# Kernel tuning notes

Hardware: AMD Instinct MI355X
Metric: run time of the kernel (lower is better)

The kernel has to match this reference:

```python
"""One inference step (DEPTH layers) of a hybrid decoder with Hymba-style parallel head groups.

Each layer:
  xn = RMSNorm(x)
  [q | k | v | u | gv] = xn @ w_in                       (one combined input projection)
  head group A (8 heads, 512 wide): sliding-window (128) grouped-query attention
      (8 q heads / 2 kv heads, head_dim 64), QK RMS-norm, rotary (theta 1e4, full head dim),
      learned per-head attention sinks, computed in banded 128-query blocks
  head group B (8 channel groups, 512 wide): chunked causal spatial gating unit
      out = gelu(u) * (tril(W_s[h]) @ norm(gelu(gv)) + b_s[h]) over 128-position chunks
  h = x + concat(RMSNorm(A), RMSNorm(B)) @ w_out         (one output projection)
  y = h + PEER(RMSNorm(h))  (128^2 single-neuron experts, 8 product-key heads, top-16)

Inputs:
  x_prompt (BATCH, SEQ, D_MODEL)           positions 0..SEQ-1
  x_sample (DEC_BATCH, DEC_SEQ, D_MODEL)   positions PAST_LEN..PAST_LEN+DEC_SEQ-1
  cache_k, cache_v (DEPTH, DEC_BATCH, WINDOW, KV_HEADS, HEAD_DIM): last WINDOW rotated/normed
      keys and values of each running sequence (positions PAST_LEN-WINDOW..PAST_LEN-1)
  weights with a leading DEPTH axis.
Outputs (tuple):
  y_prompt (BATCH, SEQ, D_MODEL)
  y_sample (DEC_BATCH, DEC_SEQ, D_MODEL)
  new_k_prompt, new_v_prompt (DEPTH, BATCH, WINDOW, KV_HEADS, HEAD_DIM)
  new_k_sample, new_v_sample (DEPTH, DEC_BATCH, WINDOW, KV_HEADS, HEAD_DIM)
  new_gm_v_sample (DEPTH, DEC_BATCH, DEC_SEQ, GM_HEADS, GM_HEAD_DIM): spatial-gate v rows of the
      new chunk started at PAST_LEN
"""
import jax, jax.numpy as jnp
from jax import lax

D_MODEL = 1024
BATCH = 1
SEQ = 16384
DEPTH = 1
DEC_BATCH = 128
DEC_SEQ = 1
PAST_LEN = 16384

HEAD_DIM = 64
ATTN_HEADS = 8
KV_HEADS = 2
GQA_GROUP = ATTN_HEADS // KV_HEADS
WINDOW = 128
ROPE_THETA = 10000.0
GM_HEADS = 8
GM_HEAD_DIM = 64
CHUNK = 128
ATTN_WIDTH = ATTN_HEADS * HEAD_DIM
KV_WIDTH = KV_HEADS * HEAD_DIM
GM_WIDTH = GM_HEADS * GM_HEAD_DIM
D_MIX = ATTN_WIDTH + GM_WIDTH
D_IN = ATTN_WIDTH + 2 * KV_WIDTH + 2 * GM_WIDTH
SPLITS = (ATTN_WIDTH, ATTN_WIDTH + KV_WIDTH, ATTN_WIDTH + 2 * KV_WIDTH, ATTN_WIDTH + 2 * KV_WIDTH + GM_WIDTH)
PEER_HEADS = 8
N_KEYS = 128
N_EXPERTS = N_KEYS * N_KEYS
D_KEY = 256
HALF_KEY = D_KEY // 2
TOPK = 16
PEER_BLOCK = 128
EPS = 1e-6
NEG_INF = -1e30


def rms_norm(x, w):
    xf = x.astype(jnp.float32)
    y = xf * lax.rsqrt(jnp.mean(xf * xf, axis=-1, keepdims=True) + EPS)
    return (y * w.astype(jnp.float32)).astype(x.dtype)


def rope(x, pos):
    half = HEAD_DIM // 2
    inv = ROPE_THETA ** (-jnp.arange(half, dtype=jnp.float32) / half)
    ang = pos.astype(jnp.float32)[:, None] * inv[None, :]
    cos = jnp.cos(ang)[:, None, :]
    sin = jnp.sin(ang)[:, None, :]
    xf = x.astype(jnp.float32)
    x1, x2 = xf[..., :half], xf[..., half:]
    return jnp.concatenate([x1 * cos - x2 * sin, x2 * cos + x1 * sin], axis=-1).astype(x.dtype)


def mixer_inputs(xn, pos, w_in, q_norm_w, k_norm_w, gm_v_norm_w):
    B, S = xn.shape[:2]
    q, k, v, u, gv = jnp.split(xn @ w_in, SPLITS, axis=-1)
    q = rope(rms_norm(q.reshape(B, S, ATTN_HEADS, HEAD_DIM), q_norm_w), pos)
    k = rope(rms_norm(k.reshape(B, S, KV_HEADS, HEAD_DIM), k_norm_w), pos)
    v = v.reshape(B, S, KV_HEADS, HEAD_DIM)
    u = jax.nn.gelu(u, approximate=False)
    gv = rms_norm(jax.nn.gelu(gv, approximate=False).reshape(B, S, GM_HEADS, GM_HEAD_DIM), gm_v_norm_w)
    return q, k, v, u, gv


def sink_attention(q, k, v, sinks, mask):
    B, N, Q = q.shape[:3]
    qg = q.reshape(B, N, Q, KV_HEADS, GQA_GROUP, HEAD_DIM).astype(jnp.float32)
    s = jnp.einsum('bnqkgd,bnlkd->bnkgql', qg, k.astype(jnp.float32)) * (HEAD_DIM ** -0.5)
    s = jnp.where(mask[None, :, None, None], s, NEG_INF)
    sink = sinks.astype(jnp.float32).reshape(KV_HEADS, GQA_GROUP)[None, None, :, :, None, None]
    m = jnp.maximum(jnp.max(s, axis=-1, keepdims=True), sink)
    p = jnp.exp(s - m)
    denom = jnp.sum(p, axis=-1, keepdims=True) + jnp.exp(sink - m)
    o = jnp.einsum('bnkgql,bnlkd->bnqkgd', p / denom, v.astype(jnp.float32))
    return o.reshape(B, N, Q, ATTN_WIDTH).astype(q.dtype)


def spatial_gate(u, gv_chunks, w_spatial, b_spatial):
    C = gv_chunks.shape[2]
    w = jnp.tril(w_spatial[:, :C, :C])
    mixed = jnp.einsum('hts,bnshd->bnthd', w, gv_chunks) + b_spatial[:, :C].T[:, :, None]
    return u * mixed.reshape(u.shape)


def merge_heads(attn, gm, out_norm_w, w_out):
    a = rms_norm(attn, out_norm_w[:ATTN_WIDTH])
    g = rms_norm(gm, out_norm_w[ATTN_WIDTH:])
    return jnp.concatenate([a, g], axis=-1) @ w_out


def peer_tokens(xn, w_query, sub_keys, expert_u, expert_v):
    n = xn.shape[0]
    q = (xn @ w_query).reshape(n, PEER_HEADS, 2, HALF_KEY).astype(jnp.float32)
    s = jnp.einsum('nhpc,hpkc->nhpk', q, sub_keys.astype(jnp.float32))
    s_top, i_top = lax.top_k(s, TOPK)
    cand = (s_top[:, :, 0, :, None] + s_top[:, :, 1, None, :]).reshape(n, PEER_HEADS, TOPK * TOPK)
    best, idx = lax.top_k(cand, TOPK)
    i1 = jnp.take_along_axis(i_top[:, :, 0], idx // TOPK, axis=-1)
    i2 = jnp.take_along_axis(i_top[:, :, 1], idx % TOPK, axis=-1)
    expert = i1 * N_KEYS + i2
    g = jax.nn.softmax(best, axis=-1)
    act = jax.nn.gelu(jnp.einsum('nhkd,nd->nhk', expert_u[expert], xn).astype(jnp.float32), approximate=False)
    return jnp.einsum('nhk,nhkd->nd', (g * act).astype(xn.dtype), expert_v[expert])


def peer(xn, w_query, sub_keys, expert_u, expert_v):
    shp = xn.shape
    flat = xn.reshape(-1, D_MODEL)
    n = flat.shape[0]
    nb = -(-n // PEER_BLOCK)
    flat = jnp.pad(flat, ((0, nb * PEER_BLOCK - n), (0, 0)))
    out = lax.map(lambda blk: peer_tokens(blk, w_query, sub_keys, expert_u, expert_v),
                  flat.reshape(nb, PEER_BLOCK, D_MODEL))
    return out.reshape(-1, D_MODEL)[:n].reshape(shp)


def setup_inputs(seed: int = 0) -> dict:
    key = jax.random.key(seed)
    ks = jax.random.split(key, 20)
    f32 = jnp.float32
    nrm = lambda k, shape, scale: (scale * jax.random.normal(k, shape)).astype(f32)
    gain = lambda k, shape: (1.0 + 0.01 * jax.random.normal(k, shape)).astype(f32)
    return {
        "x_prompt": nrm(ks[0], (BATCH, SEQ, D_MODEL), 1.0),
        "x_sample": nrm(ks[1], (DEC_BATCH, DEC_SEQ, D_MODEL), 1.0),
        "cache_k": nrm(ks[2], (DEPTH, DEC_BATCH, WINDOW, KV_HEADS, HEAD_DIM), 1.0),
        "cache_v": nrm(ks[3], (DEPTH, DEC_BATCH, WINDOW, KV_HEADS, HEAD_DIM), 1.0),
        "norm_mix_w": gain(ks[4], (DEPTH, D_MODEL)),
        "w_in": nrm(ks[5], (DEPTH, D_MODEL, D_IN), D_MODEL ** -0.5),
        "q_norm_w": gain(ks[6], (DEPTH, HEAD_DIM)),
        "k_norm_w": gain(ks[7], (DEPTH, HEAD_DIM)),
        "sinks": nrm(ks[8], (DEPTH, ATTN_HEADS), 0.5),
        "gm_v_norm_w": gain(ks[9], (DEPTH, GM_HEADS, GM_HEAD_DIM)),
        "w_spatial": nrm(ks[10], (DEPTH, GM_HEADS, CHUNK, CHUNK), CHUNK ** -0.5),
        "b_spatial": (1.0 + 0.1 * jax.random.normal(ks[11], (DEPTH, GM_HEADS, CHUNK))).astype(f32),
        "out_norm_w": gain(ks[12], (DEPTH, D_MIX)),
        "w_out": nrm(ks[13], (DEPTH, D_MIX, D_MODEL), D_MIX ** -0.5),
        "norm_ffn_w": gain(ks[14], (DEPTH, D_MODEL)),
        "w_query": nrm(ks[15], (DEPTH, D_MODEL, PEER_HEADS * D_KEY), D_MODEL ** -0.5),
        "sub_keys": nrm(ks[16], (DEPTH, PEER_HEADS, 2, N_KEYS, HALF_KEY), HALF_KEY ** -0.5),
        "expert_u": nrm(ks[17], (DEPTH, N_EXPERTS, D_MODEL), D_MODEL ** -0.5),
        "expert_v": nrm(ks[18], (DEPTH, N_EXPERTS, D_MODEL), D_MODEL ** -0.5),
    }


def reference(x_prompt, x_sample, cache_k, cache_v, norm_mix_w, w_in, q_norm_w, k_norm_w, sinks,
              gm_v_norm_w, w_spatial, b_spatial, out_norm_w, w_out, norm_ffn_w, w_query, sub_keys,
              expert_u, expert_v):
    pos_p = jnp.arange(SEQ, dtype=jnp.int32)
    pos_s = PAST_LEN + jnp.arange(DEC_SEQ, dtype=jnp.int32)
    nb = SEQ // WINDOW
    qi = jnp.arange(WINDOW)[:, None]
    kj = jnp.arange(2 * WINDOW)[None, :]
    diff = qi + WINDOW - kj
    band = (diff >= 0) & (diff < WINDOW)
    mask_p = band[None] & ((jnp.arange(nb)[:, None, None] > 0) | (kj[None] >= WINDOW))
    si = jnp.arange(DEC_SEQ)[:, None]
    sj = jnp.arange(WINDOW + DEC_SEQ)[None, :]
    sdiff = si + WINDOW - sj
    mask_s = ((sdiff >= 0) & (sdiff < WINDOW))[None]

    h_p, h_s = x_prompt, x_sample
    nk_p, nv_p, nk_s, nv_s, ngv_s = [], [], [], [], []
    for layer in range(DEPTH):
        xn = rms_norm(h_p, norm_mix_w[layer])
        q, k, v, u, gv = mixer_inputs(xn, pos_p, w_in[layer], q_norm_w[layer], k_norm_w[layer], gm_v_norm_w[layer])
        kb = k.reshape(BATCH, nb, WINDOW, KV_HEADS, HEAD_DIM)
        vb = v.reshape(BATCH, nb, WINDOW, KV_HEADS, HEAD_DIM)
        pad_blk = ((0, 0), (1, 0), (0, 0), (0, 0), (0, 0))
        k_band = jnp.concatenate([jnp.pad(kb[:, :-1], pad_blk), kb], axis=2)
        v_band = jnp.concatenate([jnp.pad(vb[:, :-1], pad_blk), vb], axis=2)
        attn = sink_attention(q.reshape(BATCH, nb, WINDOW, ATTN_HEADS, HEAD_DIM), k_band, v_band,
                              sinks[layer], mask_p).reshape(BATCH, SEQ, ATTN_WIDTH)
        gm = spatial_gate(u, gv.reshape(BATCH, SEQ // CHUNK, CHUNK, GM_HEADS, GM_HEAD_DIM),
                          w_spatial[layer], b_spatial[layer])
        h_p = h_p + merge_heads(attn, gm, out_norm_w[layer], w_out[layer])
        h_p = h_p + peer(rms_norm(h_p, norm_ffn_w[layer]), w_query[layer], sub_keys[layer], expert_u[layer], expert_v[layer])
        nk_p.append(k[:, -WINDOW:])
        nv_p.append(v[:, -WINDOW:])
        xn = rms_norm(h_s, norm_mix_w[layer])
        q, k, v, u, gv = mixer_inputs(xn, pos_s, w_in[layer], q_norm_w[layer], k_norm_w[layer], gm_v_norm_w[layer])
        k_all = jnp.concatenate([cache_k[layer].astype(k.dtype), k], axis=1)
        v_all = jnp.concatenate([cache_v[layer].astype(v.dtype), v], axis=1)
        attn = sink_attention(q[:, None], k_all[:, None], v_all[:, None], sinks[layer],
                              mask_s).reshape(DEC_BATCH, DEC_SEQ, ATTN_WIDTH)
        gm = spatial_gate(u, gv[:, None], w_spatial[layer], b_spatial[layer])
        h_s = h_s + merge_heads(attn, gm, out_norm_w[layer], w_out[layer])
        h_s = h_s + peer(rms_norm(h_s, norm_ffn_w[layer]), w_query[layer], sub_keys[layer], expert_u[layer], expert_v[layer])
        nk_s.append(k_all[:, -WINDOW:])
        nv_s.append(v_all[:, -WINDOW:])
        ngv_s.append(gv)
    return (h_p, h_s, jnp.stack(nk_p), jnp.stack(nv_p), jnp.stack(nk_s), jnp.stack(nv_s), jnp.stack(ngv_s))
```

## Files before the change

kernel.hip:

```cpp
#include <hip/hip_runtime.h>
#include <hip/hip_cooperative_groups.h>
#include <cstdio>
#include <cstdint>
namespace pg8 {
#define PG8_LAS __attribute__((address_space(3)))
typedef unsigned short bf16_t;
typedef short bf16x8 __attribute__((ext_vector_type(8)));
typedef float f32x4 __attribute__((ext_vector_type(4)));
typedef unsigned u32x4 __attribute__((ext_vector_type(4)));
constexpr int BM = 256, BK = 64, HALF = 128, HTB = HALF * BK * 2  , STAGE_BYTES = 8 * HTB, NXCD = 8, WGM = 8;

__host__ __device__ __forceinline__ int lds_byte(int r, int c) { const int st = (r >> 4) * 2 + (c >> 5), rr = r & 15, cc = c & 31, ob = rr * 64 + cc * 2; return st * 1024 + (ob ^ (((ob >> 9) & 1) << 5)); }
__host__ __device__ __forceinline__ void stage_rc(int b, int& R, int& C) { const int st = b / 1024, sb = b % 1024, swz = sb ^ (((sb >> 9) & 1) << 5); R = (st >> 1) * 16 + swz / 64; C = (st & 1) * 32 + (swz % 64) / 2; }
__host__ __device__ __forceinline__ int perm32(int rho) { const int n = rho >> 4, i = rho & 15; return 8 * (i >> 2) + 4 * n + (i & 3); }

struct Unit { int pm, pn; };
struct Gemm { const bf16_t* A; const bf16_t* Bt; int M, N, K; };

struct StaticOrder {
    int nM, nN, nwg, G, c;
    __host__ __device__ void init(int M, int N, int G_, int c_) { nM = M / BM; nN = N / BM; nwg = nM * nN; G = G_; c = c_; }
    __host__ __device__ bool next(int i, Unit& u) const {
        const long L = (long)i * G + c; if (L >= nwg) return false;
        int wgid = (int)L; { const int q = nwg / NXCD, r = nwg % NXCD, xcd = wgid % NXCD, off = wgid / NXCD; wgid = (xcd < r ? xcd * (q + 1) : r * (q + 1) + (xcd - r) * q) + off; }
// ... 104 lines not shown
            PG8_WAIT_V(6); PG8_BAR; PG8_MMA(1, 1, At, B1); PG8_BAR;
            }
        }
        if constexpr (ALIGN_EPI) { if (wr == 0) PG8_BAR; }
        if constexpr (!Epi::AFTER_DRAIN) { E(acc, cur, wr, wc, fr, fq); S.done(cur); }
        if (!has_next) break;
#pragma unroll
        for (int a = 0; a < 2; ++a)
#pragma unroll
            for (int b = 0; b < 2; ++b)
#pragma unroll
                for (int m = 0; m < 4; ++m)
#pragma unroll
                    for (int n = 0; n < 2; ++n) acc[a][b][m][n] = (f32x4){0.f, 0.f, 0.f, 0.f};
        cur = nxt; cA = nA; cB = nB; ++ui;
        if constexpr (ALIGN_EPI) { if (wr == 1) PG8_BAR; }
    }
    PG8_WAIT_V(0);
    if constexpr (!ALIGN_EPI) { if (wr == 0) PG8_BAR; }
    PG8_BAR;
    if constexpr (Epi::AFTER_DRAIN) { E.fused(acc, cur, wr, wc, fr, fq, lds, wid, lane); S.done(cur); }
#undef PG8_SA
#undef PG8_SB
#undef PG8_STAGE
#undef PG8_LDA
#undef PG8_LDB
#undef PG8_MMA
#undef PG8_WAIT_V
#undef PG8_WAIT_L
#undef PG8_BAR
#undef PG8_SCHED
}
}

constexpr int DM = 1024, SEQ = 16384, NSMP = 128, MTOK = SEQ + NSMP  , MP = 16640  ;
constexpr int DIN = 1792, NQ = 2048, NEXP = 16384;
constexpr float EPS = 1e-6f;
constexpr int NWAVES = 8;

#define GAS __attribute__((address_space(1)))
#define LAS __attribute__((address_space(3)))
typedef unsigned short bf16;
typedef unsigned u32x4 __attribute__((ext_vector_type(4)));
typedef unsigned u32x2 __attribute__((ext_vector_type(2)));
typedef float f32x4 __attribute__((ext_vector_type(4)));
typedef float f32x2 __attribute__((ext_vector_type(2)));
typedef float f32x16 __attribute__((ext_vector_type(16)));
typedef short bf16x8 __attribute__((ext_vector_type(8)));
typedef short s16x4 __attribute__((ext_vector_type(4)));
typedef unsigned short u16x4 __attribute__((ext_vector_type(4)));
typedef int i32x2 __attribute__((ext_vector_type(2)));
typedef __bf16 bf16x2_t __attribute__((ext_vector_type(2)));

constexpr size_t MiB = 1u << 20;
constexpr size_t WS_CTL = 0, CTL_ZERO_BYTES = 1 * MiB;
constexpr size_t WS_WIN = 1 * MiB;
constexpr size_t WS_WO = 5 * MiB;
constexpr size_t WS_WQ = 7 * MiB;
constexpr size_t WS_SK = 11 * MiB;
constexpr size_t WS_WSB = 11 * MiB + 512 * 1024;
constexpr size_t WS_ROWSS = 12 * MiB;
constexpr size_t WS_ROPE = 14 * MiB;
constexpr size_t WS_EU = 20 * MiB;
constexpr size_t WS_EV = 52 * MiB;
constexpr size_t WS_A0 = 84 * MiB;
constexpr size_t WS_A1 = 117 * MiB;
constexpr size_t WS_QB = 150 * MiB;
constexpr size_t WS_KB = 167 * MiB;
constexpr size_t WS_VB = 172 * MiB;
constexpr size_t WS_UB = 177 * MiB;
constexpr size_t WS_GVB = 194 * MiB;
constexpr size_t WS_QP = 150 * MiB;
constexpr size_t WS_PART = 150 * MiB;
constexpr size_t WS_RID = 216 * MiB;
constexpr size_t WS_RG = 221 * MiB;
constexpr size_t WS_RW = 230 * MiB;
constexpr size_t WS_ROUTE = 216 * MiB;
constexpr size_t WS_END = 256 * MiB;
static_assert(WS_A0 + (size_t)MP * DM * 2 <= WS_A1 && WS_A1 + (size_t)MP * DM * 2 <= WS_QB && WS_QP + (size_t)MP * NQ * 2 <= WS_ROUTE && WS_RW + (size_t)MTOK * 128 * 4 <= WS_END && WS_RID + (size_t)MTOK * 128 * 2 <= WS_RG && WS_RG + (size_t)MTOK * 128 * 4 <= WS_RW && WS_PART + (size_t)8 * MTOK * 128 * 4 <= WS_ROUTE, "ws map");
static_assert(WS_GVB + (size_t)MP * 512 * 2 <= WS_ROUTE && WS_ROPE + (size_t)16385 * 64 * 4 <= WS_EU && WS_ROWSS + (size_t)16 * MP * 4 <= WS_ROPE, "ws map 2");

constexpr size_t O_Y = 0, O_NKP = 16908288, O_NVP = 16924672, O_NKS = 16941056, O_NVS = 19038208, O_NGV = 21135360, O_END = 21200896;

constexpr int CW_BAR = 4096;

constexpr int SCR_BYTES = 147456;
constexpr int MISC_OFF = SCR_BYTES;
constexpr int LDS_BYTES = SCR_BYTES + 1024;

__device__ __forceinline__ unsigned f2bf(float f) { unsigned u = __builtin_bit_cast(unsigned, f); return (u + 0x7fffu + ((u >> 16) & 1u)) >> 16; }
__device__ __forceinline__ unsigned pk2(float lo, float hi) { f32x2 v = {lo, hi}; bf16x2_t b = __builtin_convertvector(v, bf16x2_t); return __builtin_bit_cast(unsigned, b); }
__device__ __forceinline__ float bf2f(unsigned short b) { return __builtin_bit_cast(float, (unsigned)b << 16); }
__device__ __forceinline__ float bflo(unsigned w) { return __builtin_bit_cast(float, w << 16); }
__device__ __forceinline__ float bfhi(unsigned w) { return __builtin_bit_cast(float, w & 0xffff0000u); }
__device__ __forceinline__ float wave_sum(float v) {
#pragma unroll
    for (int o = 1; o < 64; o <<= 1) v += __shfl_xor(v, o);
    return v;
}
__device__ __forceinline__ float wave_max(float v) {
#pragma unroll
    for (int o = 1; o < 64; o <<= 1) v = fmaxf(v, __shfl_xor(v, o));
    return v;
}
__device__ __forceinline__ int crow(int reg, int h) { return (reg & 3) + 8 * (reg >> 2) + 4 * h; }
__device__ __forceinline__ float gelu1(float v) { f32x2 r = pg8::gelu_pk((f32x2){v, v}); return r.x; }
#define MFMA32(a, b, c) __builtin_amdgcn_mfma_f32_32x32x16_bf16((a), (b), (c), 0, 0, 0)
typedef short v4i16_t __attribute__((ext_vector_type(4)));
__device__ __forceinline__ s16x4 vtr(LAS unsigned char* p) { return __builtin_bit_cast(s16x4, __builtin_amdgcn_ds_read_tr16_b64_v4i16((LAS v4i16_t*)p)); }

#define XB_TMO      128
#define XB_XCNT(j)  (256  + 64 * (j))
#define XB_XSUB(j)  (1280 + 64 * (j))
// ... 216 lines not shown
    asm volatile("s_waitcnt lgkmcnt(0)" ::: "memory");
}

__device__ __forceinline__ void p0_prologue(Frame& F) {
    LAS float* scr = (LAS float*)(F.lds + F.wave * 16384);
    const int gw = F.bid * NWAVES + F.wave, NGW = F.G * NWAVES, lane = F.lane;
    const int gt = F.bid * 512 + F.tid, NGT = F.G * 512;
    const float* const* in = F.in;
    unsigned char* ws = F.ws;
    { constexpr int I_IN = 16 * (DIN / 32), I_O = 16 * (DM / 32), I_Q = 16 * (NQ / 32);
      for (int it = gw; it < I_IN + I_O + I_Q; it += NGW) {
          int r = it;
          if (r < I_IN) { p0_transpose_item(in[5], in[4], DM, DIN, (bf16*)(ws + WS_WIN), true, scr, r, lane); continue; } r -= I_IN;
          if (r < I_O) { p0_transpose_item(in[13], in[12], DM, DM, (bf16*)(ws + WS_WO), false, scr, r, lane); continue; } r -= I_O;
          p0_transpose_item(in[15], in[14], DM, NQ, (bf16*)(ws + WS_WQ), false, scr, r, lane);
      } }
    for (int row = gw; row < MP; row += NGW) {
        bf16* o0 = (bf16*)(ws + WS_A0) + (size_t)row * DM;
        if (row < MTOK) {
            const f32x4* xr = (const f32x4*)xrow_ptr(in[0], in[1], row) + lane;
            f32x4 v[4]; float s = 0.f;
#pragma unroll
            for (int j = 0; j < 4; ++j) { v[j] = xr[64 * j]; s += (v[j][0] * v[j][0] + v[j][1] * v[j][1]) + (v[j][2] * v[j][2] + v[j][3] * v[j][3]); }
            const float r1 = rsqrtf(wave_sum(s) * (1.0f / DM) + EPS);
#pragma unroll
            for (int j = 0; j < 4; ++j) { u32x2 w; w.x = pk2(v[j][0] * r1, v[j][1] * r1); w.y = pk2(v[j][2] * r1, v[j][3] * r1); ((u32x2*)o0)[64 * j + lane] = w; }
        } else {
            bf16* o1 = (bf16*)(ws + WS_A1) + (size_t)row * DM;
#pragma unroll
            for (int j = 0; j < 4; ++j) { ((u32x2*)o0)[64 * j + lane] = (u32x2){0u, 0u}; ((u32x2*)o1)[64 * j + lane] = (u32x2){0u, 0u}; }
        }
    }
    for (int row = gw; row < 2 * NEXP; row += NGW) {
        const int e = row & (NEXP - 1);
        const float* src = (row < NEXP ? in[17] : in[18]) + (size_t)e * DM;
        bf16* dst = (bf16*)(ws + (row < NEXP ? WS_EU : WS_EV));
        f32x4 v[4];
#pragma unroll
        for (int j = 0; j < 4; ++j) v[j] = ((const f32x4*)src)[64 * j + lane];
#pragma unroll
        for (int j = 0; j < 4; ++j) { u32x2 w; w.x = pk2(v[j][0], v[j][1]); w.y = pk2(v[j][2], v[j][3]);
            *(u32x2*)(dst + ((size_t)(2 * j + (lane >> 5)) * NEXP + e) * 128 + 4 * (lane & 31)) = w; }
    }
    for (int i = gt; i < 262144 / 4; i += NGT) { const f32x4 v = ((const f32x4*)in[16])[i]; u32x2 w; w.x = pk2(v[0], v[1]); w.y = pk2(v[2], v[3]); ((u32x2*)(ws + WS_SK))[i] = w; }
    for (int i = gt; i < 131072 / 4; i += NGT) { f32x4 v = ((const f32x4*)in[10])[i]; const int e0 = 4 * i, t = (e0 >> 7) & 127, s0 = e0 & 127;
        if (s0 + 0 > t) v[0] = 0.f; if (s0 + 1 > t) v[1] = 0.f; if (s0 + 2 > t) v[2] = 0.f; if (s0 + 3 > t) v[3] = 0.f;
        u32x2 w; w.x = pk2(v[0], v[1]); w.y = pk2(v[2], v[3]); ((u32x2*)(ws + WS_WSB))[i] = w; }
    for (int i = gt; i < 16385 * 32; i += NGT) { const int pos = i >> 5, fi = i & 31;
        const float inv = (float)exp2(-(double)fi * (13.287712379549449 / 32.0));
        const float ang = (float)pos * inv;
        double s, c; sincos((double)ang, &s, &c);
        ((f32x2*)(ws + WS_ROPE))[i] = (f32x2){(float)c, (float)s}; }
    for (int i = gt; i < 2 * NSMP * (127 * 128 / 4); i += NGT) { const int kv = i / (NSMP * 4064), r = i % (NSMP * 4064), b = r / 4064, o = r % 4064;
        const f32x4 v = ((const f32x4*)((kv ? in[3] : in[2]) + (size_t)b * 16384 + 128))[o];
        ((f32x4*)(F.out + (kv ? O_NVS : O_NKS) + (size_t)b * 16384))[o] = v; }
}

constexpr int VS_STRIDE = 272, GS_STRIDE = 1040, RED_OFF = 143360;

__device__ __forceinline__ void store_norm_tile(const f32x16 (&O)[2], float scale, bf16* base  , int h) {
#pragma unroll
    for (int dt = 0; dt < 2; ++dt)
#pragma unroll
        for (int g = 0; g < 4; ++g) { u32x2 w; w.x = pk2(O[dt][4 * g] * scale, O[dt][4 * g + 1] * scale); w.y = pk2(O[dt][4 * g + 2] * scale, O[dt][4 * g + 3] * scale);
            *(u32x2*)(base + 32 * dt + 8 * g + 4 * h) = w; }
}

__device__ __forceinline__ void attn_unit(Frame& F, int tq) {
    const int t0 = 32 * tq, w = F.wave, lane = F.lane, r = lane & 31, h = lane >> 5, kvh = w >> 2;
    const bf16* Qb = (const bf16*)(F.ws + WS_QB); const bf16* Kb = (const bf16*)(F.ws + WS_KB); const bf16* Vb = (const bf16*)(F.ws + WS_VB);
    LAS unsigned char* vs = F.lds; LAS float* red = (LAS float*)(F.lds + RED_OFF);
    for (int ci = F.tid; ci < 160 * 16; ci += 512) { const int ks = ci >> 4, c16 = ci & 15, pos = t0 - 128 + ks;
        u32x4 v = (u32x4){0u, 0u, 0u, 0u}; if (pos >= 0) v = *(const u32x4*)(Vb + (size_t)pos * 128 + c16 * 8);
        *(LAS u32x4*)(vs + ks * VS_STRIDE + c16 * 16) = v; }
    bf16x8 qf[4];
// ... 228 lines not shown
    LAS unsigned* ib = (LAS unsigned*)(F.lds + w * 2048 + lane * 32);
#pragma unroll
    for (int p = 0; p < 2; ++p)
#pragma unroll
        for (int d = 0; d < 4; ++d) ib[p * 4 + d] = (unsigned)(T[p][4 * d] & 127) | ((unsigned)(T[p][4 * d + 1] & 127) << 8) | ((unsigned)(T[p][4 * d + 2] & 127) << 16) | ((unsigned)(T[p][4 * d + 3] & 127) << 24);
    float best[16]; int ex[16];
    LAS unsigned char* ibb = (LAS unsigned char*)ib;
#pragma unroll
    for (int k = 0; k < 16; ++k) { best[k] = key2f(c0[k]); const int tag = c0[k] & 255; ex[k] = (int)ibb[tag >> 4] * 128 + (int)ibb[16 + (tag & 15)]; }
    float den = 0.f;
#pragma unroll
    for (int k = 0; k < 16; ++k) { best[k] = __expf(best[k] - key2f(c0[0])); den += best[k]; }
    const float rd = 1.0f / den;
    if (token < MTOK) {
        u32x4* di = (u32x4*)(F.ws + WS_RID + ((size_t)token * 128 + head * 16) * 2);
        di[0] = (u32x4){(unsigned)ex[0] | ((unsigned)ex[1] << 16), (unsigned)ex[2] | ((unsigned)ex[3] << 16), (unsigned)ex[4] | ((unsigned)ex[5] << 16), (unsigned)ex[6] | ((unsigned)ex[7] << 16)};
        di[1] = (u32x4){(unsigned)ex[8] | ((unsigned)ex[9] << 16), (unsigned)ex[10] | ((unsigned)ex[11] << 16), (unsigned)ex[12] | ((unsigned)ex[13] << 16), (unsigned)ex[14] | ((unsigned)ex[15] << 16)};
        f32x4* dg = (f32x4*)(F.ws + WS_RG + ((size_t)token * 128 + head * 16) * 4);
#pragma unroll
        for (int k = 0; k < 16; k += 4) dg[k >> 2] = (f32x4){best[k] * rd, best[k + 1] * rd, best[k + 2] * rd, best[k + 3] * rd};
    }
}

typedef __bf16 bf16x2v __attribute__((ext_vector_type(2)));
__device__ __forceinline__ float dot2bf(unsigned a, unsigned b, float acc) { return __builtin_amdgcn_fdot2_f32_bf16(__builtin_bit_cast(bf16x2v, a), __builtin_bit_cast(bf16x2v, b), acc, false); }
template <int CTRL> __device__ __forceinline__ float dpp_f(float v) { return __builtin_bit_cast(float, __builtin_amdgcn_update_dpp(0, __builtin_bit_cast(int, v), CTRL, 0xf, 0xf, false)); }
__device__ __forceinline__ float rowsum16(float v) {
    v += dpp_f<0x128>(v);
    v += dpp_f<0x141>(v);
    v += dpp_f<0x4E>(v);
    v += dpp_f<0xB1>(v);
    return v;
}
__device__ __forceinline__ void upass_token(Frame& F, int t, int x) {
    const int lane = F.lane, g = lane >> 4, c = lane & 15;
    const float* hp = F.out + (size_t)t * DM + 128 * x + 8 * c;
    const float* nf = F.in[14] + 128 * x + 8 * c;
    const float* rs = (const float*)(F.ws + WS_ROWSS) + (size_t)t * 16;
    float ss = 0.f;
#pragma unroll
    for (int q = 0; q < 4; ++q) { const f32x4 v = *(const f32x4*)(rs + 4 * q); ss += (v[0] + v[1]) + (v[2] + v[3]); }
    const float r2 = rsqrtf(ss * (1.0f / DM) + EPS);
    const f32x4 h0 = *(const f32x4*)hp, h1 = *(const f32x4*)(hp + 4), n0 = *(const f32x4*)nf, n1 = *(const f32x4*)(nf + 4);
    unsigned xs[4];
    xs[0] = pk2(h0[0] * r2 * n0[0], h0[1] * r2 * n0[1]); xs[1] = pk2(h0[2] * r2 * n0[2], h0[3] * r2 * n0[3]);
    xs[2] = pk2(h1[0] * r2 * n1[0], h1[1] * r2 * n1[1]); xs[3] = pk2(h1[2] * r2 * n1[2], h1[3] * r2 * n1[3]);
    const unsigned short* idp = (const unsigned short*)(F.ws + WS_RID) + (size_t)t * 128 + 32 * g + c;
    const int id_lo = idp[0], id_hi = idp[16];
    const unsigned char* slab = F.ws + WS_EU + (size_t)x * NEXP * 256 + 16 * c;
    float res_lo = 0.f, res_hi = 0.f;
#pragma unroll
    for (int i = 0; i < 32; ++i) {
        const int e = __shfl(i < 16 ? id_lo : id_hi, (lane & 48) + (i & 15));
        const u32x4 row = *(const u32x4*)(slab + (size_t)e * 256);
        float d = dot2bf(row[0], xs[0], 0.f); d = dot2bf(row[1], xs[1], d); d = dot2bf(row[2], xs[2], d); d = dot2bf(row[3], xs[3], d);
        d = rowsum16(d);
        if (i < 16) res_lo = (c == (i & 15)) ? d : res_lo; else res_hi = (c == (i & 15)) ? d : res_hi;
    }
    float* pp = (float*)(F.ws + WS_PART) + ((size_t)x * MTOK + t) * 128 + 32 * g + c;
    pp[0] = res_lo; pp[16] = res_hi;
}
__device__ __forceinline__ void vpass_token(Frame& F, int t, int x) {
    const int lane = F.lane, g = lane >> 4, c = lane & 15;
    const unsigned short* idp = (const unsigned short*)(F.ws + WS_RID) + (size_t)t * 128 + 32 * g + c;
    const int id_lo = idp[0], id_hi = idp[16];
    const float* wp = (const float*)(F.ws + WS_RW) + (size_t)t * 128 + 32 * g + c;
    const float w_lo = wp[0], w_hi = wp[16];
    const unsigned char* slab = F.ws + WS_EV + (size_t)x * NEXP * 256 + 16 * c;
    float acc[8];
#pragma unroll
    for (int j = 0; j < 8; ++j) acc[j] = 0.f;
#pragma unroll
    for (int i = 0; i < 32; ++i) {
        const int src = (lane & 48) + (i & 15);
        const int e = __shfl(i < 16 ? id_lo : id_hi, src);
        const float wv = __shfl(i < 16 ? w_lo : w_hi, src);
        const u32x4 row = *(const u32x4*)(slab + (size_t)e * 256);
#pragma unroll
        for (int k = 0; k < 4; ++k) { acc[2 * k] += wv * bflo(row[k]); acc[2 * k + 1] += wv * bfhi(row[k]); }
    }
#pragma unroll
    for (int j = 0; j < 8; ++j) { acc[j] += __shfl_xor(acc[j], 16); acc[j] += __shfl_xor(acc[j], 32); }
    if (g == 0) {
        float* hp = F.out + (size_t)t * DM + 128 * x + 8 * c;
        const f32x4 h0 = *(const f32x4*)hp, h1 = *(const f32x4*)(hp + 4);
        *(f32x4*)hp = (f32x4){h0[0] + acc[0], h0[1] + acc[1], h0[2] + acc[2], h0[3] + acc[3]};
        *(f32x4*)(hp + 4) = (f32x4){h1[0] + acc[4], h1[1] + acc[5], h1[2] + acc[6], h1[3] + acc[7]};
    }
}

namespace cg = cooperative_groups;
constexpr int NPHASE = 9;
#ifndef DUPMASK
#define DUPMASK 0
#endif
#ifndef SKIPMASK
#define SKIPMASK 0
#endif
#ifndef MK_BAR_KIND
#define MK_BAR_KIND 2
#endif

__global__ void __launch_bounds__(NWAVES * 64, 2) mk_fwd(Args args) {
    extern __shared__ __attribute__((aligned(16))) unsigned char lds_raw[];
    Frame F;
    F.lds = (LAS unsigned char*)lds_raw;
    F.tid = threadIdx.x; F.lane = F.tid & 63; F.wave = __builtin_amdgcn_readfirstlane(F.tid >> 6);
    F.G = gridDim.x; F.bid = blockIdx.x;
    F.in = args.in; F.out = args.out; F.ws = args.ws;
    volatile LAS unsigned* MISC = (volatile LAS unsigned*)(F.lds + MISC_OFF);
    for (int u = F.tid; u < (LDS_BYTES - MISC_OFF) / 4; u += NWAVES * 64) ((LAS unsigned*)(F.lds + MISC_OFF))[u] = 0u;
    __syncthreads();
    XcdBarrier bar; bar.bar = (unsigned*)(F.ws + WS_CTL) + CW_BAR; bar.x = 0; bar.st = nullptr;
    if (args.use_bar == 2) bar = xcd_barrier_post((unsigned*)(F.ws + WS_CTL) + CW_BAR, MISC + 8);
    const int lo = args.ph_lo, hi = args.ph_hi;
#define IN(k) (lo <= (k) && (k) < hi)
#define SEAM(k) do { if (IN(k) && IN((k) + 1)) { if (args.use_bar == 2) xcd_barrier(bar); else cg::this_grid().sync(); } } while (0)

    if (IN(0) && !(SKIPMASK & 1)) for (int rep_ = 0; rep_ < (((DUPMASK >> 0) & 1) ? 2 : 1); ++rep_) { p0_prologue(F); }
    SEAM(0);
    if (IN(1) && !(SKIPMASK & 2)) for (int rep_ = 0; rep_ < (((DUPMASK >> 1) & 1) ? 2 : 1); ++rep_) {
        pg8::Gemm g{(const pg8::bf16_t*)(F.ws + WS_A0), (const pg8::bf16_t*)(F.ws + WS_WIN), MP, DIN, DM}; pg8::StaticOrder S; S.init(MP, DIN, F.G, F.bid);
        EpiIn E{(bf16*)(F.ws + WS_QB), (bf16*)(F.ws + WS_KB), (bf16*)(F.ws + WS_VB), (bf16*)(F.ws + WS_UB), (bf16*)(F.ws + WS_GVB), (const float*)(F.ws + WS_ROPE), F.in[6], F.in[7], F.in[9], F.out};
        pg8::gemm_phase<EpiIn, pg8::StaticOrder, true, true>(F.lds, g, S, E);
    }
    SEAM(1);
    if (IN(2) && !(SKIPMASK & 4)) for (int rep_ = 0; rep_ < (((DUPMASK >> 2) & 1) ? 2 : 1); ++rep_) {
        constexpr int NU = 512 + 512 + NSMP;
        for (int u = F.bid; u < NU; u += F.G) {
            if (u < 512) gate_unit(F, (u & ~3) | (3 - (u & 3)));
            else if (u < 1024) attn_unit(F, u - 512);
            else sample_unit(F, u - 1024);
        }
    }
    SEAM(2);
    if (IN(3) && !(SKIPMASK & 8)) for (int rep_ = 0; rep_ < (((DUPMASK >> 3) & 1) ? 2 : 1); ++rep_) {
        pg8::Gemm g{(const pg8::bf16_t*)(F.ws + WS_A1), (const pg8::bf16_t*)(F.ws + WS_WO), MP, DM, DM}; pg8::StaticOrder S; S.init(MP, DM, F.G, F.bid);
        EpiOut E{F.in[0], F.in[1], F.out, (bf16*)(F.ws + WS_A0), (float*)(F.ws + WS_ROWSS)};
        pg8::gemm_phase<EpiOut, pg8::StaticOrder, true, true>(F.lds, g, S, E);
    }
    SEAM(3);
    if (IN(4) && !(SKIPMASK & 16)) for (int rep_ = 0; rep_ < (((DUPMASK >> 4) & 1) ? 2 : 1); ++rep_) {
        pg8::Gemm g{(const pg8::bf16_t*)(F.ws + WS_A0), (const pg8::bf16_t*)(F.ws + WS_WQ), MP, NQ, DM}; pg8::StaticOrder S; S.init(MP, NQ, F.G, F.bid);
        EpiQ E{(bf16*)(F.ws + WS_QP), (const float*)(F.ws + WS_ROWSS)};
        pg8::gemm_phase<EpiQ, pg8::StaticOrder, true, true>(F.lds, g, S, E);
    }
    SEAM(4);
    if (IN(5) && !(SKIPMASK & 32)) for (int rep_ = 0; rep_ < (((DUPMASK >> 5) & 1) ? 2 : 1); ++rep_) {
        const int gw = F.bid * NWAVES + F.wave, NGW = F.G * NWAVES;
        for (int t = gw; t < (MP / 32) * 4; t += NGW) route_task(F, t >> 2, t & 3);
    }
    SEAM(5);
    if (IN(6) && !(SKIPMASK & 64)) for (int rep_ = 0; rep_ < (((DUPMASK >> 6) & 1) ? 2 : 1); ++rep_) {
        const int x = F.bid & 7, nb = (F.G - x + 7) >> 3, gwx = (F.bid >> 3) * NWAVES + F.wave;
        for (int t = gwx; t < MTOK; t += nb * NWAVES) upass_token(F, t, x);
    }
    SEAM(6);
    if (IN(7) && !(SKIPMASK & 128)) for (int rep_ = 0; rep_ < (((DUPMASK >> 7) & 1) ? 2 : 1); ++rep_) {
        const int gt = F.bid * 512 + F.tid, NGT = F.G * 512;
        const float* part = (const float*)(F.ws + WS_PART); const float* rg = (const float*)(F.ws + WS_RG); float* rw = (float*)(F.ws + WS_RW);
        for (int i = gt; i < MTOK * 128; i += NGT) {
            float d = 0.f;
#pragma unroll
            for (int xx = 0; xx < 8; ++xx) d += part[(size_t)xx * MTOK * 128 + i];
            rw[i] = rg[i] * gelu1(d);
        }
    }
    SEAM(7);
    if (IN(8)) {
        const int x = F.bid & 7, nb = (F.G - x + 7) >> 3, gwx = (F.bid >> 3) * NWAVES + F.wave;
        for (int t = gwx; t < MTOK; t += nb * NWAVES) vpass_token(F, t, x);
    }
#undef IN
#undef SEAM
}

#ifndef MK_N_LAUNCHES
#define MK_N_LAUNCHES 1
#endif
extern "C" void kernel_launch(void* const* d_in, const int* in_sizes, int n_in, void* d_out, int out_size, void* d_ws, size_t ws_size, hipStream_t stream) {
    static int grid = 0;
    if (grid == 0) {
        if (n_in != 19 || out_size != (int)O_END || ws_size < WS_END) { fprintf(stderr, "kernel_launch: unexpected shapes (n_in %d out %d ws %zu)\n", n_in, out_size, ws_size); grid = -1; return; }
        int dev = 0, cus = 0, per_cu = 0;
        hipGetDevice(&dev); hipDeviceGetAttribute(&cus, hipDeviceAttributeMultiprocessorCount, dev);
        if (hipFuncSetAttribute((const void*)mk_fwd, hipFuncAttributeMaxDynamicSharedMemorySize, LDS_BYTES) != hipSuccess) { fprintf(stderr, "kernel_launch: hipFuncSetAttribute failed\n"); grid = -1; return; }
        if (hipOccupancyMaxActiveBlocksPerMultiprocessor(&per_cu, (const void*)mk_fwd, NWAVES * 64, LDS_BYTES) != hipSuccess || per_cu < 1) { fprintf(stderr, "kernel_launch: occupancy query says %d\n", per_cu); }
        (void)hipGetLastError();
        grid = cus;
    }
    if (grid < 0) return;
    hipMemsetAsync((char*)d_ws + WS_CTL, 0, CTL_ZERO_BYTES, stream);
    Args a{};
    for (int i = 0; i < 19; ++i) a.in[i] = (const float*)d_in[i];
    a.out = (float*)d_out; a.ws = (unsigned char*)d_ws;
#if MK_N_LAUNCHES == 1
    a.ph_lo = 0; a.ph_hi = NPHASE; a.use_bar = MK_BAR_KIND;
    void* kargs[] = {&a};
    hipError_t e = hipLaunchCooperativeKernel((const void*)mk_fwd, dim3(grid), dim3(NWAVES * 64), kargs, LDS_BYTES, stream);
    if (e != hipSuccess) fprintf(stderr, "cooperative launch failed: %s (grid %d)\n", hipGetErrorString(e), grid);
#else
    for (int li = 0; li < NPHASE; ++li) {
        a.ph_lo = li; a.ph_hi = li + 1; a.use_bar = 0;
        hipLaunchKernelGGL(mk_fwd, dim3(grid), dim3(NWAVES * 64), LDS_BYTES, stream, a);
// ... 4 lines not shown
```

Before: 1.130 ms.

## Quantize PEER expert weights to int8 and software-pipeline the gather passes

```diff
diff --git a/kernel.hip b/kernel.hip
--- a/kernel.hip
+++ b/kernel.hip
@@ -160,6 +160,9 @@
 #undef PG8_SCHED
 }
 }
+#ifndef VPROBE
+#define VPROBE 0
+#endif
 
 constexpr int DM = 1024, SEQ = 16384, NSMP = 128, MTOK = SEQ + NSMP  , MP = 16640  ;
 constexpr int DIN = 1792, NQ = 2048, NEXP = 16384;
@@ -189,6 +192,7 @@
 constexpr size_t WS_WSB = 11 * MiB + 512 * 1024;
 constexpr size_t WS_ROWSS = 12 * MiB;
 constexpr size_t WS_ROPE = 14 * MiB;
+constexpr size_t WS_SU = 19 * MiB;
 constexpr size_t WS_EU = 20 * MiB;
 constexpr size_t WS_EV = 52 * MiB;
 constexpr size_t WS_A0 = 84 * MiB;
@@ -206,7 +210,7 @@
 constexpr size_t WS_ROUTE = 216 * MiB;
 constexpr size_t WS_END = 256 * MiB;
 static_assert(WS_A0 + (size_t)MP * DM * 2 <= WS_A1 && WS_A1 + (size_t)MP * DM * 2 <= WS_QB && WS_QP + (size_t)MP * NQ * 2 <= WS_ROUTE && WS_RW + (size_t)MTOK * 128 * 4 <= WS_END && WS_RID + (size_t)MTOK * 128 * 2 <= WS_RG && WS_RG + (size_t)MTOK * 128 * 4 <= WS_RW && WS_PART + (size_t)8 * MTOK * 128 * 4 <= WS_ROUTE, "ws map");
-static_assert(WS_GVB + (size_t)MP * 512 * 2 <= WS_ROUTE && WS_ROPE + (size_t)16385 * 64 * 4 <= WS_EU && WS_ROWSS + (size_t)16 * MP * 4 <= WS_ROPE, "ws map 2");
+static_assert(WS_GVB + (size_t)MP * 512 * 2 <= WS_ROUTE && WS_ROPE + (size_t)16385 * 64 * 4 <= WS_SU && WS_ROWSS + (size_t)16 * MP * 4 <= WS_ROPE, "ws map 2");
 
 constexpr size_t O_Y = 0, O_NKP = 16908288, O_NVP = 16924672, O_NKS = 16941056, O_NVS = 19038208, O_NGV = 21135360, O_END = 21200896;
 
@@ -489,15 +493,22 @@
         }
     }
     for (int row = gw; row < 2 * NEXP; row += NGW) {
-        const int e = row & (NEXP - 1);
-        const float* src = (row < NEXP ? in[17] : in[18]) + (size_t)e * DM;
-        bf16* dst = (bf16*)(ws + (row < NEXP ? WS_EU : WS_EV));
-        f32x4 v[4];
-#pragma unroll
-        for (int j = 0; j < 4; ++j) v[j] = ((const f32x4*)src)[64 * j + lane];
-#pragma unroll
-        for (int j = 0; j < 4; ++j) { u32x2 w; w.x = pk2(v[j][0], v[j][1]); w.y = pk2(v[j][2], v[j][3]);
-            *(u32x2*)(dst + ((size_t)(2 * j + (lane >> 5)) * NEXP + e) * 128 + 4 * (lane & 31)) = w; }
+        const int e = row & (NEXP - 1); const bool isv = row >= NEXP;
+        const float* src = (isv ? in[18] : in[17]) + (size_t)e * DM;
+        unsigned char* dst = ws + (isv ? WS_EV : WS_EU);
+        f32x4 v[4]; float am = 0.f;
+#pragma unroll
+        for (int j = 0; j < 4; ++j) { v[j] = ((const f32x4*)src)[64 * j + lane]; am = fmaxf(am, fmaxf(fmaxf(fabsf(v[j][0]), fabsf(v[j][1])), fmaxf(fabsf(v[j][2]), fabsf(v[j][3])))); }
+        am = wave_max(am);
+        const float sc = am > 0.f ? am * (1.0f / 127.0f) : 1.0f, isc = 1.0f / sc;
+        if (lane == 0) ((float*)(ws + WS_SU))[row] = sc;
+        const unsigned bias = isv ? 0x80808080u : 0u;
+#pragma unroll
+        for (int j = 0; j < 4; ++j) {
+            const int q0 = (int)rintf(v[j][0] * isc), q1 = (int)rintf(v[j][1] * isc), q2 = (int)rintf(v[j][2] * isc), q3 = (int)rintf(v[j][3] * isc);
+            const unsigned w = ((unsigned)q0 & 255u) | (((unsigned)q1 & 255u) << 8) | (((unsigned)q2 & 255u) << 16) | (((unsigned)q3 & 255u) << 24);
+            *(unsigned*)(dst + ((size_t)(2 * j + (lane >> 5)) * NEXP + e) * 128 + 4 * (lane & 31)) = w ^ bias;
+        }
     }
     for (int i = gt; i < 262144 / 4; i += NGT) { const f32x4 v = ((const f32x4*)in[16])[i]; u32x2 w; w.x = pk2(v[0], v[1]); w.y = pk2(v[2], v[3]); ((u32x2*)(ws + WS_SK))[i] = w; }
     for (int i = gt; i < 131072 / 4; i += NGT) { f32x4 v = ((const f32x4*)in[10])[i]; const int e0 = 4 * i, t = (e0 >> 7) & 127, s0 = e0 & 127;
@@ -792,65 +803,145 @@
     v += dpp_f<0xB1>(v);
     return v;
 }
-__device__ __forceinline__ void upass_token(Frame& F, int t, int x) {
-    const int lane = F.lane, g = lane >> 4, c = lane & 15;
-    const float* hp = F.out + (size_t)t * DM + 128 * x + 8 * c;
-    const float* nf = F.in[14] + 128 * x + 8 * c;
+template <int CTRL> __device__ __forceinline__ int dpp_i(int v) { return __builtin_amdgcn_update_dpp(0, v, CTRL, 0xf, 0xf, false); }
+__device__ __forceinline__ void st_f32x4_nt(float* p, f32x4 v) { asm volatile("global_store_dwordx4 %0, %1, off\n\ts_nop 1" :: "v"(p), "v"(v)); }
+__device__ __forceinline__ void st_f32_nt(float* p, float v) { asm volatile("global_store_dword %0, %1, off\n\ts_nop 1" :: "v"(p), "v"(v)); }
+struct UMeta { int idpk; f32x4 h[4]; f32x4 rs[4]; };
+struct UTok { int xq[4]; float sx; };
+__device__ __forceinline__ UMeta u_load_meta(Frame& F, int t, int x, int lane, int c) {
+    UMeta m;
+    const unsigned short* idp = (const unsigned short*)(F.ws + WS_RID) + (size_t)t * 128 + lane;
+    m.idpk = (int)idp[0] | ((int)idp[64] << 16);
+    const float* hp = F.out + (size_t)t * DM + 128 * x + 16 * c;
     const float* rs = (const float*)(F.ws + WS_ROWSS) + (size_t)t * 16;
+#pragma unroll
+    for (int q = 0; q < 4; ++q) { m.h[q] = *(const f32x4*)(hp + 4 * q); m.rs[q] = *(const f32x4*)(rs + 4 * q); }
+    return m;
+}
+__device__ __forceinline__ UTok u_quant(const UMeta& m, const float (&nfv)[16]) {
     float ss = 0.f;
 #pragma unroll
-    for (int q = 0; q < 4; ++q) { const f32x4 v = *(const f32x4*)(rs + 4 * q); ss += (v[0] + v[1]) + (v[2] + v[3]); }
+    for (int q = 0; q < 4; ++q) ss += (m.rs[q][0] + m.rs[q][1]) + (m.rs[q][2] + m.rs[q][3]);
     const float r2 = rsqrtf(ss * (1.0f / DM) + EPS);
-    const f32x4 h0 = *(const f32x4*)hp, h1 = *(const f32x4*)(hp + 4), n0 = *(const f32x4*)nf, n1 = *(const f32x4*)(nf + 4);
-    unsigned xs[4];
-    xs[0] = pk2(h0[0] * r2 * n0[0], h0[1] * r2 * n0[1]); xs[1] = pk2(h0[2] * r2 * n0[2], h0[3] * r2 * n0[3]);
-    xs[2] = pk2(h1[0] * r2 * n1[0], h1[1] * r2 * n1[1]); xs[3] = pk2(h1[2] * r2 * n1[2], h1[3] * r2 * n1[3]);
-    const unsigned short* idp = (const unsigned short*)(F.ws + WS_RID) + (size_t)t * 128 + 32 * g + c;
-    const int id_lo = idp[0], id_hi = idp[16];
-    const unsigned char* slab = F.ws + WS_EU + (size_t)x * NEXP * 256 + 16 * c;
-    float res_lo = 0.f, res_hi = 0.f;
-#pragma unroll
-    for (int i = 0; i < 32; ++i) {
-        const int e = __shfl(i < 16 ? id_lo : id_hi, (lane & 48) + (i & 15));
-        const u32x4 row = *(const u32x4*)(slab + (size_t)e * 256);
-        float d = dot2bf(row[0], xs[0], 0.f); d = dot2bf(row[1], xs[1], d); d = dot2bf(row[2], xs[2], d); d = dot2bf(row[3], xs[3], d);
-        d = rowsum16(d);
-        if (i < 16) res_lo = (c == (i & 15)) ? d : res_lo; else res_hi = (c == (i & 15)) ? d : res_hi;
-    }
-    float* pp = (float*)(F.ws + WS_PART) + ((size_t)x * MTOK + t) * 128 + 32 * g + c;
-    pp[0] = res_lo; pp[16] = res_hi;
-}
-__device__ __forceinline__ void vpass_token(Frame& F, int t, int x) {
-    const int lane = F.lane, g = lane >> 4, c = lane & 15;
-    const unsigned short* idp = (const unsigned short*)(F.ws + WS_RID) + (size_t)t * 128 + 32 * g + c;
-    const int id_lo = idp[0], id_hi = idp[16];
-    const float* wp = (const float*)(F.ws + WS_RW) + (size_t)t * 128 + 32 * g + c;
-    const float w_lo = wp[0], w_hi = wp[16];
-    const unsigned char* slab = F.ws + WS_EV + (size_t)x * NEXP * 256 + 16 * c;
-    float acc[8];
-#pragma unroll
-    for (int j = 0; j < 8; ++j) acc[j] = 0.f;
-#pragma unroll
-    for (int i = 0; i < 32; ++i) {
-        const int src = (lane & 48) + (i & 15);
-        const int e = __shfl(i < 16 ? id_lo : id_hi, src);
-        const float wv = __shfl(i < 16 ? w_lo : w_hi, src);
-        const u32x4 row = *(const u32x4*)(slab + (size_t)e * 256);
-#pragma unroll
-        for (int k = 0; k < 4; ++k) { acc[2 * k] += wv * bflo(row[k]); acc[2 * k + 1] += wv * bfhi(row[k]); }
-    }
-#pragma unroll
-    for (int j = 0; j < 8; ++j) { acc[j] += __shfl_xor(acc[j], 16); acc[j] += __shfl_xor(acc[j], 32); }
-    if (g == 0) {
-        float* hp = F.out + (size_t)t * DM + 128 * x + 8 * c;
-        const f32x4 h0 = *(const f32x4*)hp, h1 = *(const f32x4*)(hp + 4);
-        *(f32x4*)hp = (f32x4){h0[0] + acc[0], h0[1] + acc[1], h0[2] + acc[2], h0[3] + acc[3]};
-        *(f32x4*)(hp + 4) = (f32x4){h1[0] + acc[4], h1[1] + acc[5], h1[2] + acc[6], h1[3] + acc[7]};
-    }
+    float xv[16]; float am = 0.f;
+#pragma unroll
+    for (int q = 0; q < 4; ++q)
+#pragma unroll
+        for (int e = 0; e < 4; ++e) { xv[4 * q + e] = m.h[q][e] * r2 * nfv[4 * q + e]; am = fmaxf(am, fabsf(xv[4 * q + e])); }
+    am = fmaxf(am, dpp_f<0x141>(am)); am = fmaxf(am, dpp_f<0x4E>(am)); am = fmaxf(am, dpp_f<0xB1>(am));
+    UTok u; u.sx = am > 0.f ? am * (1.0f / 127.0f) : 1.0f; const float isx = 1.0f / u.sx;
+#pragma unroll
+    for (int q = 0; q < 4; ++q) { const int q0 = (int)rintf(xv[4 * q] * isx), q1 = (int)rintf(xv[4 * q + 1] * isx), q2 = (int)rintf(xv[4 * q + 2] * isx), q3 = (int)rintf(xv[4 * q + 3] * isx);
+        u.xq[q] = (int)(((unsigned)q0 & 255u) | (((unsigned)q1 & 255u) << 8) | (((unsigned)q2 & 255u) << 16) | (((unsigned)q3 & 255u) << 24)); }
+    return u;
+}
+__device__ __forceinline__ void issue_rows(const unsigned char* slab, int idpk, int g, int hsh, u32x4 (&rows)[16]) {
+#pragma unroll
+    for (int i = 0; i < 16; ++i) { const int v = __shfl(idpk, 16 * (g & 3) + i); const int e = (v >> hsh) & 0xffff;
+#if VPROBE == 1
+        rows[i] = (u32x4){(unsigned)e, (unsigned)e * 3u, (unsigned)e * 5u, (unsigned)e * 7u};
+#else
+        rows[i] = *(const u32x4*)(slab + (size_t)e * 128);
+#endif
+    }
+}
+__device__ __forceinline__ void u_compute(Frame& F, const UTok& u, const u32x4 (&rows)[16], int t, int x, int g, int c, bool valid) {
+    float res0 = 0.f, res1 = 0.f;
+#pragma unroll
+    for (int i = 0; i < 16; ++i) {
+        int d = __builtin_amdgcn_sdot4((int)rows[i][0], u.xq[0], 0, false); d = __builtin_amdgcn_sdot4((int)rows[i][1], u.xq[1], d, false);
+        d = __builtin_amdgcn_sdot4((int)rows[i][2], u.xq[2], d, false); d = __builtin_amdgcn_sdot4((int)rows[i][3], u.xq[3], d, false);
+        d += dpp_i<0x141>(d); d += dpp_i<0x4E>(d); d += dpp_i<0xB1>(d);
+        const float df = (float)d * u.sx;
+        if (i < 8) res0 = (c == (i & 7)) ? df : res0; else res1 = (c == (i & 7)) ? df : res1;
+    }
+    if (valid) { float* pp = (float*)(F.ws + WS_PART) + ((size_t)x * MTOK + t) * 128 + 16 * g + c; st_f32_nt(pp, res0); st_f32_nt(pp + 8, res1); }
+}
+__device__ __forceinline__ void upass(Frame& F, int x, int t_first, int stride) {
+    const int lane = F.lane, g = lane >> 3, c = lane & 7, hsh = (g >> 2) * 16;
+    const unsigned char* slab = F.ws + WS_EU + (size_t)x * NEXP * 128 + 16 * c;
+    float nfv[16];
+    { const float* nf = F.in[14] + 128 * x + 16 * c;
+#pragma unroll
+      for (int q = 0; q < 4; ++q) { const f32x4 v = *(const f32x4*)(nf + 4 * q); nfv[4 * q] = v[0]; nfv[4 * q + 1] = v[1]; nfv[4 * q + 2] = v[2]; nfv[4 * q + 3] = v[3]; } }
+#define TCL(t) ((t) < MTOK ? (t) : MTOK - 1)
+    if (t_first >= MTOK) return;
+    UMeta m0 = u_load_meta(F, TCL(t_first), x, lane, c), m1 = u_load_meta(F, TCL(t_first + stride), x, lane, c);
+    u32x4 A[16], B[16];
+    UTok ua = u_quant(m0, nfv), ub;
+    issue_rows(slab, m0.idpk, g, hsh, A);
+    for (int t = t_first; t < MTOK; t += 2 * stride) {
+        m0 = u_load_meta(F, TCL(t + 2 * stride), x, lane, c);
+        ub = u_quant(m1, nfv); issue_rows(slab, m1.idpk, g, hsh, B);
+        u_compute(F, ua, A, t, x, g, c, true);
+        m1 = u_load_meta(F, TCL(t + 3 * stride), x, lane, c);
+        ua = u_quant(m0, nfv); issue_rows(slab, m0.idpk, g, hsh, A);
+        u_compute(F, ub, B, t + stride, x, g, c, t + stride < MTOK);
+    }
+}
+
+struct VMeta { int idpk; float w_lo, w_hi; };
+__device__ __forceinline__ VMeta v_load_meta(Frame& F, int t, int lane) {
+    VMeta m;
+    const unsigned short* idp = (const unsigned short*)(F.ws + WS_RID) + (size_t)t * 128 + lane;
+    m.idpk = (int)idp[0] | ((int)idp[64] << 16);
+    const float* wp = (const float*)(F.ws + WS_RW) + (size_t)t * 128 + lane;
+    m.w_lo = wp[0]; m.w_hi = wp[64];
+    return m;
+}
+__device__ __forceinline__ void v_hload(Frame& F, int t, int x, int c, f32x4 (&hv)[4]) {
+    const float* hp = F.out + (size_t)t * DM + 128 * x + 16 * c;
+#pragma unroll
+    for (int q = 0; q < 4; ++q) hv[q] = *(const f32x4*)(hp + 4 * q);
+}
+__device__ __forceinline__ void v_compute(Frame& F, const VMeta& m, const u32x4 (&rows)[16], const f32x4 (&hv)[4], int t, int x, int g, int c, bool valid) {
+    float* hp = F.out + (size_t)t * DM + 128 * x + 16 * c;
+    const bool hiw = g >= 4;
+    float acc[16]; float sw = 0.f;
+#pragma unroll
+    for (int j = 0; j < 16; ++j) acc[j] = 0.f;
+#pragma unroll
+    for (int i = 0; i < 16; ++i) {
+        const int src = 16 * (g & 3) + i;
+        const float wl = __shfl(m.w_lo, src), wh = __shfl(m.w_hi, src);
+        const float wv = hiw ? wh : wl;
+        sw += wv;
+#pragma unroll
+        for (int k = 0; k < 4; ++k) { const unsigned rw_ = rows[i][k];
+            acc[4 * k] += wv * (float)(rw_ & 255u); acc[4 * k + 1] += wv * (float)((rw_ >> 8) & 255u);
+            acc[4 * k + 2] += wv * (float)((rw_ >> 16) & 255u); acc[4 * k + 3] += wv * (float)(rw_ >> 24); }
+    }
+#pragma unroll
+    for (int j = 0; j < 16; ++j) { float a = acc[j] - 128.f * sw; a += dpp_f<0x128>(a); a += __shfl_xor(a, 16); a += __shfl_xor(a, 32); acc[j] = a; }
+    if (g == 0 && valid) {
+#pragma unroll
+        for (int q = 0; q < 4; ++q) st_f32x4_nt(hp + 4 * q, (f32x4){hv[q][0] + acc[4 * q], hv[q][1] + acc[4 * q + 1], hv[q][2] + acc[4 * q + 2], hv[q][3] + acc[4 * q + 3]});
+    }
+}
+__device__ __forceinline__ void vpass(Frame& F, int x, int t_first, int stride) {
+    const int lane = F.lane, g = lane >> 3, c = lane & 7, hsh = (g >> 2) * 16;
+    const unsigned char* slab = F.ws + WS_EV + (size_t)x * NEXP * 128 + 16 * c;
+    if (t_first >= MTOK) return;
+    VMeta m0 = v_load_meta(F, TCL(t_first), lane), m1 = v_load_meta(F, TCL(t_first + stride), lane), m2, m3;
+    u32x4 A[16], B[16]; f32x4 hvA[4], hvB[4];
+    issue_rows(slab, m0.idpk, g, hsh, A); v_hload(F, TCL(t_first), x, c, hvA);
+    for (int t = t_first; t < MTOK; t += 2 * stride) {
+        m2 = v_load_meta(F, TCL(t + 2 * stride), lane);
+        issue_rows(slab, m1.idpk, g, hsh, B); v_hload(F, TCL(t + stride), x, c, hvB);
+        v_compute(F, m0, A, hvA, t, x, g, c, true);
+        m3 = v_load_meta(F, TCL(t + 3 * stride), lane);
+        issue_rows(slab, m2.idpk, g, hsh, A); v_hload(F, TCL(t + 2 * stride), x, c, hvA);
+        v_compute(F, m1, B, hvB, TCL(t + stride), x, g, c, t + stride < MTOK);
+        m0 = m2; m1 = m3;
+    }
+#undef TCL
 }
 
 namespace cg = cooperative_groups;
 constexpr int NPHASE = 9;
+#ifndef VPROBE
+#define VPROBE 0
+#endif
 #ifndef DUPMASK
 #define DUPMASK 0
 #endif
@@ -913,23 +1004,25 @@
     SEAM(5);
     if (IN(6) && !(SKIPMASK & 64)) for (int rep_ = 0; rep_ < (((DUPMASK >> 6) & 1) ? 2 : 1); ++rep_) {
         const int x = F.bid & 7, nb = (F.G - x + 7) >> 3, gwx = (F.bid >> 3) * NWAVES + F.wave;
-        for (int t = gwx; t < MTOK; t += nb * NWAVES) upass_token(F, t, x);
+        upass(F, x, gwx, nb * NWAVES);
     }
     SEAM(6);
     if (IN(7) && !(SKIPMASK & 128)) for (int rep_ = 0; rep_ < (((DUPMASK >> 7) & 1) ? 2 : 1); ++rep_) {
         const int gt = F.bid * 512 + F.tid, NGT = F.G * 512;
         const float* part = (const float*)(F.ws + WS_PART); const float* rg = (const float*)(F.ws + WS_RG); float* rw = (float*)(F.ws + WS_RW);
+        const unsigned short* rid = (const unsigned short*)(F.ws + WS_RID); const float* su = (const float*)(F.ws + WS_SU);
         for (int i = gt; i < MTOK * 128; i += NGT) {
             float d = 0.f;
 #pragma unroll
             for (int xx = 0; xx < 8; ++xx) d += part[(size_t)xx * MTOK * 128 + i];
-            rw[i] = rg[i] * gelu1(d);
+            const int e = rid[i];
+            rw[i] = rg[i] * gelu1(d * su[e]) * su[NEXP + e];
         }
     }
     SEAM(7);
     if (IN(8)) {
         const int x = F.bid & 7, nb = (F.G - x + 7) >> 3, gwx = (F.bid >> 3) * NWAVES + F.wave;
-        for (int t = gwx; t < MTOK; t += nb * NWAVES) vpass_token(F, t, x);
+        vpass(F, x, gwx, nb * NWAVES);
     }
 #undef IN
 #undef SEAM
```

Result: faster. 1.009 ms (-10.7%).
